# Optimization experiments

Hardware: AMD Instinct MI355X
Metric: run time of the kernel (lower is better)

Reference implementation:

```python
"""Hybrid decoder trunk: interleaved MoBA block-sparse attention / Conformer convolution layers, each followed by a PEER product-key expert channel mixer.

Inputs: x (BATCH, SEQ, D_MODEL) float32 plus learned parameters (see setup_inputs).
Output: (BATCH, SEQ, D_MODEL).
Layer i uses mixer (i mod 2): 0 -> MoBA attention with a shared T5 relative-position bias, 1 -> Conformer convolution module.
Every layer: x += mixer(rmsnorm(x)); x += peer(rmsnorm(x)). Final rmsnorm.
"""
import math
import jax, jax.numpy as jnp
from jax import lax

D_MODEL = 1024
BATCH = 4
SEQ = 8192
DEPTH = 2

N_MIXERS = 2
N_HEADS = 16
HEAD_DIM = D_MODEL // N_HEADS
MOBA_BLOCK = 256
MOBA_TOPK = 3
Q_CHUNK = 64
REL_BUCKETS = 32
REL_MAX_DIST = 128
CONV_WIDTH = 31
PEER_HEADS = 8
PEER_NKEYS = 128
PEER_NEXPERTS = PEER_NKEYS * PEER_NKEYS
PEER_KEY_DIM = 256
PEER_HALF = PEER_KEY_DIM // 2
PEER_TOPK = 16
PEER_CHUNK = 128
EPS = 1e-6
NEG = -1e30


def rmsnorm(x, g):
    xf = x.astype(jnp.float32)
    y = xf * lax.rsqrt(jnp.mean(xf * xf, axis=-1, keepdims=True) + EPS)
    return (y * g.astype(jnp.float32)).astype(x.dtype)


def layernorm(x, g, b):
    xf = x.astype(jnp.float32)
    mu = jnp.mean(xf, axis=-1, keepdims=True)
    var = jnp.mean(jnp.square(xf - mu), axis=-1, keepdims=True)
    y = (xf - mu) * lax.rsqrt(var + EPS)
    return (y * g.astype(jnp.float32) + b.astype(jnp.float32)).astype(x.dtype)


def t5_bucket(dist):
    """dist = q_pos - k_pos (int32); causal T5 bucketing into REL_BUCKETS buckets."""
    max_exact = REL_BUCKETS // 2
    d = jnp.maximum(dist, 0)
    df = jnp.maximum(d, 1).astype(jnp.float32)
    large = max_exact + (jnp.log(df / max_exact) / math.log(REL_MAX_DIST / max_exact)
                         * (REL_BUCKETS - max_exact)).astype(jnp.int32)
    large = jnp.minimum(large, REL_BUCKETS - 1)
    return jnp.where(d < max_exact, d, large)


def moba_attention(h, w_qkv, w_o, rel_bias):
    B, S, D = h.shape
    qkv = h @ w_qkv
    q, k, v = jnp.split(qkv, 3, axis=-1)
    to_heads = lambda t: t.reshape(B, S, N_HEADS, HEAD_DIM).transpose(0, 2, 1, 3)
    q, k, v = to_heads(q), to_heads(k), to_heads(v)
    nb = -(-S // MOBA_BLOCK)
    pad = nb * MOBA_BLOCK - S
    k = jnp.pad(k, ((0, 0), (0, 0), (0, pad), (0, 0)))
    v = jnp.pad(v, ((0, 0), (0, 0), (0, pad), (0, 0)))
    k_blocks = k.reshape(B, N_HEADS, nb, MOBA_BLOCK, HEAD_DIM)
    v_blocks = v.reshape(B, N_HEADS, nb, MOBA_BLOCK, HEAD_DIM)
    k_mean = jnp.mean(k_blocks.astype(jnp.float32), axis=3).astype(k.dtype)
    n_sel = min(MOBA_TOPK, nb)
    scale = HEAD_DIM ** -0.5
    b_ix = jnp.arange(B)[:, None, None, None]
    h_ix = jnp.arange(N_HEADS)[:, None, None, None]
    blk_pos = jnp.arange(MOBA_BLOCK, dtype=jnp.int32)
    n_chunks = S // Q_CHUNK

    def chunk(c):
        q0 = c * Q_CHUNK
        own = q0 // MOBA_BLOCK
        qc = lax.dynamic_slice_in_dim(q, q0, Q_CHUNK, axis=2)
        q_pos = q0 + jnp.arange(Q_CHUNK, dtype=jnp.int32)
        gate = jnp.einsum('bhqd,bhnd->bhqn', qc, k_mean).astype(jnp.float32)
        past = jnp.arange(nb) < own
        gate = jnp.where(past, gate, NEG)
        _, sel = lax.top_k(gate, n_sel)
        sel_valid = sel < own
        k_sel = k_blocks[b_ix, jnp.arange(N_HEADS)[None, :, None, None], sel]
        v_sel = v_blocks[b_ix, jnp.arange(N_HEADS)[None, :, None, None], sel]
        s_sel = jnp.einsum('bhqd,bhqnkd->bhqnk', qc, k_sel).astype(jnp.float32) * scale
        k_pos_sel = sel[..., None] * MOBA_BLOCK + blk_pos
        bucket_sel = t5_bucket(q_pos[None, None, :, None, None] - k_pos_sel)
        bias_sel = rel_bias[h_ix[None], bucket_sel].astype(jnp.float32)
        s_sel = jnp.where(sel_valid[..., None], s_sel + bias_sel, NEG)
        k_own = lax.dynamic_slice_in_dim(k, own * MOBA_BLOCK, MOBA_BLOCK, axis=2)
        v_own = lax.dynamic_slice_in_dim(v, own * MOBA_BLOCK, MOBA_BLOCK, axis=2)
        s_own = jnp.einsum('bhqd,bhkd->bhqk', qc, k_own).astype(jnp.float32) * scale
        dist_own = q_pos[:, None] - (own * MOBA_BLOCK + blk_pos)[None, :]
        bias_own = rel_bias[:, t5_bucket(dist_own)].astype(jnp.float32)
        s_own = jnp.where(dist_own >= 0, s_own + bias_own[None], NEG)
        logits = jnp.concatenate([s_own, s_sel.reshape(B, N_HEADS, Q_CHUNK, n_sel * MOBA_BLOCK)], axis=-1)
        p = jax.nn.softmax(logits, axis=-1)
        p_own = p[..., :MOBA_BLOCK].astype(v.dtype)
        p_sel = p[..., MOBA_BLOCK:].reshape(B, N_HEADS, Q_CHUNK, n_sel, MOBA_BLOCK).astype(v.dtype)
        return (jnp.einsum('bhqk,bhkd->bhqd', p_own, v_own)
                + jnp.einsum('bhqnk,bhqnkd->bhqd', p_sel, v_sel))

    outs = lax.map(chunk, jnp.arange(n_chunks, dtype=jnp.int32))
    o = outs.transpose(1, 0, 3, 2, 4).reshape(B, S, D)
    return o @ w_o


def conformer_conv(h, w_pw1, b_pw1, w_dw, b_dw, ln_g, ln_b, w_pw2, b_pw2):
    a = h @ w_pw1 + b_pw1
    val, gate = jnp.split(a, 2, axis=-1)
    u = val * jax.nn.sigmoid(gate)
    u = lax.conv_general_dilated(u, w_dw[:, None, :], window_strides=(1,),
                                 padding=[(CONV_WIDTH - 1, 0)],
                                 dimension_numbers=('NWC', 'WIO', 'NWC'),
                                 feature_group_count=D_MODEL) + b_dw
    u = jax.nn.silu(layernorm(u, ln_g, ln_b))
    return u @ w_pw2 + b_pw2


def peer(h, w_pq, sub_keys, expert_u, expert_v):
    B, S, D = h.shape
    T = B * S
    xt = h.reshape(T, D)
    q = (xt @ w_pq).reshape(T, PEER_HEADS, 2, PEER_HALF)
    s = jnp.einsum('thcd,hcnd->thcn', q, sub_keys).astype(jnp.float32)
    top_s, top_i = lax.top_k(s, PEER_TOPK)
    cand_s = top_s[:, :, 0, :, None] + top_s[:, :, 1, None, :]
    cand_i = top_i[:, :, 0, :, None] * PEER_NKEYS + top_i[:, :, 1, None, :]
    best_s, best_pos = lax.top_k(cand_s.reshape(T, PEER_HEADS, PEER_TOPK * PEER_TOPK), PEER_TOPK)
    experts = jnp.take_along_axis(cand_i.reshape(T, PEER_HEADS, PEER_TOPK * PEER_TOPK), best_pos, axis=-1)
    gates = jax.nn.softmax(best_s, axis=-1)
    nc = T // PEER_CHUNK

    def chunk(args):
        xc, ec, gc = args
        u = expert_u[ec]
        act = jax.nn.gelu(jnp.einsum('cd,chkd->chk', xc, u))
        w = gc.astype(xc.dtype) * act
        return jnp.einsum('chk,chkd->cd', w, expert_v[ec])

    out = lax.map(chunk, (xt.reshape(nc, PEER_CHUNK, D),
                          experts.reshape(nc, PEER_CHUNK, PEER_HEADS, PEER_TOPK),
                          gates.reshape(nc, PEER_CHUNK, PEER_HEADS, PEER_TOPK)))
    return out.reshape(B, S, D)


def setup_inputs(seed: int = 0) -> dict:
    key = jax.random.key(seed)
    ks = jax.random.split(key, 24)
    n_attn = (DEPTH + 1) // 2
    n_conv = DEPTH // 2
    D = D_MODEL
    nrm = lambda k, shape, s: jax.random.normal(k, shape, jnp.float32) * s
    return {
        "x": nrm(ks[0], (BATCH, SEQ, D), 1.0),
        "rel_bias": nrm(ks[1], (N_HEADS, REL_BUCKETS), 0.2),
        "norm_mix": 1.0 + nrm(ks[2], (DEPTH, D), 0.05),
        "norm_ffn": 1.0 + nrm(ks[3], (DEPTH, D), 0.05),
        "attn_w_qkv": nrm(ks[4], (n_attn, D, 3 * D), D ** -0.5),
        "attn_w_o": nrm(ks[5], (n_attn, D, D), D ** -0.5),
        "conv_w_pw1": nrm(ks[6], (n_conv, D, 2 * D), D ** -0.5),
        "conv_b_pw1": nrm(ks[7], (n_conv, 2 * D), 0.01),
        "conv_w_dw": nrm(ks[8], (n_conv, CONV_WIDTH, D), CONV_WIDTH ** -0.5),
        "conv_b_dw": nrm(ks[9], (n_conv, D), 0.01),
        "conv_ln_g": 1.0 + nrm(ks[10], (n_conv, D), 0.05),
        "conv_ln_b": nrm(ks[11], (n_conv, D), 0.01),
        "conv_w_pw2": nrm(ks[12], (n_conv, D, D), D ** -0.5),
        "conv_b_pw2": nrm(ks[13], (n_conv, D), 0.01),
        "peer_w_q": nrm(ks[14], (DEPTH, D, PEER_HEADS * PEER_KEY_DIM), D ** -0.5),
        "peer_sub_keys": nrm(ks[15], (DEPTH, PEER_HEADS, 2, PEER_NKEYS, PEER_HALF), PEER_HALF ** -0.5),
        "peer_u": nrm(ks[16], (DEPTH, PEER_NEXPERTS, D), D ** -0.5),
        "peer_v": nrm(ks[17], (DEPTH, PEER_NEXPERTS, D), (PEER_HEADS * PEER_TOPK) ** -0.5),
        "norm_final": 1.0 + nrm(ks[18], (D,), 0.05),
    }


def reference(x, rel_bias, norm_mix, norm_ffn, attn_w_qkv, attn_w_o,
              conv_w_pw1, conv_b_pw1, conv_w_dw, conv_b_dw, conv_ln_g, conv_ln_b,
              conv_w_pw2, conv_b_pw2, peer_w_q, peer_sub_keys, peer_u, peer_v, norm_final):
    for i in range(DEPTH):
        h = rmsnorm(x, norm_mix[i])
        j = i // N_MIXERS
        if i % N_MIXERS == 0:
            mix = moba_attention(h, attn_w_qkv[j], attn_w_o[j], rel_bias)
        else:
            mix = conformer_conv(h, conv_w_pw1[j], conv_b_pw1[j], conv_w_dw[j], conv_b_dw[j],
                                 conv_ln_g[j], conv_ln_b[j], conv_w_pw2[j], conv_b_pw2[j])
        x = x + mix
        h = rmsnorm(x, norm_ffn[i])
        x = x + peer(h, peer_w_q[i], peer_sub_keys[i], peer_u[i], peer_v[i])
    return rmsnorm(x, norm_final)
```

## Files before the change

kernel.hip:

```cpp
#include <hip/hip_runtime.h>
#include <hip/hip_cooperative_groups.h>
#include <cstdio>
#include <cstdint>
namespace cg = cooperative_groups;

constexpr int BATCH = 4, SEQ = 8192, DM = 1024, NTOK = BATCH * SEQ;
constexpr int NHEAD = 16, HD = 64, MBLK = 256, NBLK = SEQ / MBLK;
constexpr int CONVW = 31;
constexpr int PH = 8, PNK = 128, PKD = 256, PHALF = 128, PTOPK = 16, NEXP = PNK * PNK;
constexpr float EPS = 1e-6f;
constexpr float LOG2E = 1.4426950408889634f;
constexpr float QSCALE = 0.125f * LOG2E;

constexpr int LDS_WTAB = 163328;
__device__ __forceinline__ int fresh_tid() {
    extern __shared__ __attribute__((aligned(16))) unsigned char lds_base_[];
    const unsigned hw = (unsigned)__builtin_amdgcn_s_getreg((5 << 11) | 4) & 63u;
    const int wv = __builtin_amdgcn_readfirstlane((int)*(volatile __attribute__((address_space(3))) unsigned*)((__attribute__((address_space(3))) unsigned char*)lds_base_ + LDS_WTAB + 4 * hw));
    int ln; asm volatile("v_mbcnt_lo_u32_b32 %0, -1, 0\n\tv_mbcnt_hi_u32_b32 %0, -1, %0" : "=v"(ln));
    int t = (wv << 6) | ln; asm volatile("" : "+v"(t)); return t; }
__device__ __forceinline__ int fresh_zero() { int z = 0; asm volatile("" : "+s"(z)); return z; }
namespace pg8 {
#define PG8_LAS __attribute__((address_space(3)))
typedef unsigned short bf16_t;
// ... 218 lines not shown
            PG8_STAGE(PG8_SB(0, 1), b2 + hstep, voffB);
            PG8_WAIT_V(6); PG8_BAR; PG8_MMA(1, 1, At, B1); PG8_BAR;
            PG8_LDB(B0, 1, 0); PG8_SCHED; PG8_LDA(At, 1, 0); PG8_STAGE(PG8_SA(0, 1), a2 + hstep, voffA);
            PG8_WAIT_L(8); PG8_BAR; PG8_WAIT_L(0); PG8_MMA(0, 0, At, B0); PG8_BAR; PG8_SCHED;
            PG8_LDB(B1, 1, 1); PG8_STAGE(PG8_SB(1, 0), b3, voffB);
            PG8_BAR; PG8_WAIT_L(0); PG8_MMA(0, 1, At, B1); PG8_BAR;
            PG8_LDA(At, 1, 1); PG8_STAGE(PG8_SA(1, 0), a3, voffA);
            PG8_BAR; PG8_WAIT_L(0); PG8_MMA(1, 0, At, B0); PG8_BAR; PG8_SCHED;
            PG8_STAGE(PG8_SB(1, 1), b3 + hstep, voffB);
            PG8_WAIT_V(6); PG8_BAR; PG8_MMA(1, 1, At, B1); PG8_BAR;
            }
        }
        if constexpr (ALIGN_EPI) { if (wr == 0) PG8_BAR; }
        if constexpr (!Epi::AFTER_DRAIN) { E(acc, cur, wr, wc, fr, fq); S.done(cur); }
        if (!has_next) break;
#pragma unroll
        for (int a = 0; a < 2; ++a)
#pragma unroll
            for (int b = 0; b < 2; ++b)
#pragma unroll
                for (int m = 0; m < 4; ++m)
#pragma unroll
                    for (int n = 0; n < 2; ++n) acc[a][b][m][n] = (f32x4){0.f, 0.f, 0.f, 0.f};
        cur = nxt; cA = nA; cB = nB; ++ui;
        if constexpr (ALIGN_EPI) { if (wr == 1) PG8_BAR; }
    }
    PG8_WAIT_V(0);
    if constexpr (!ALIGN_EPI) { if (wr == 0) PG8_BAR; }
    PG8_BAR;
    if constexpr (Epi::AFTER_DRAIN) { E.fused(acc, cur, wr, wc, fr, fq, lds, wid, lane); S.done(cur); }
#undef PG8_SA
#undef PG8_SB
#undef PG8_STAGE
#undef PG8_LDA
#undef PG8_LDB
#undef PG8_MMA
#undef PG8_WAIT_V
#undef PG8_WAIT_L
#undef PG8_BAR
#undef PG8_SCHED
}
}

#define DUPMODE 0
#define DUPMASK 0
constexpr size_t MiB = 1u << 20;
constexpr size_t WS_WQK = 1 * MiB, WS_WV = 5 * MiB, WS_WO = 7 * MiB, WS_WPW1 = 9 * MiB, WS_WPW2 = 13 * MiB, WS_WPQ = 15 * MiB  , WS_SUBK = 23 * MiB  ;
constexpr size_t WS_KMEAN = 24 * MiB  , WS_KNMAX = 24 * MiB + 768 * 1024  , WS_RINV0 = 25 * MiB  , WS_RINV2 = 25 * MiB + 512 * 1024;
constexpr size_t WS_SLAB1 = 26 * MiB  , WS_SLAB3 = 28 * MiB, WS_SLAB2 = 30 * MiB  ;
constexpr size_t WS_CENSUS = 0  , WS_BAR = 4096  , WS_CTL_BYTES = 20480  ;
constexpr size_t WS_P8 = 32 * MiB  , WS_PSC = 96 * MiB  , WS_XQ = 64 * MiB  , WS_XS = 100 * MiB  ;
constexpr size_t WS_R0 = 160 * MiB  , WS_R1 = 224 * MiB  , WS_R2 = 288 * MiB  , WS_R3 = 352 * MiB  ;
constexpr size_t WS_WQ = 104 * MiB  , WS_WSC = 108 * MiB  ;
constexpr size_t WS_EXP = 416 * MiB  , WS_GATE = 424 * MiB  , WS_S2 = 440 * MiB  , WS_END = 504 * MiB;

constexpr int NWAVES = 8, NTHREADS = NWAVES * 64;
constexpr int LDS_BYTES = 163840;

#define LAS __attribute__((address_space(3)))
typedef unsigned short bf16;
typedef unsigned v4u __attribute__((ext_vector_type(4)));
typedef unsigned v2u __attribute__((ext_vector_type(2)));
typedef float f32x4 __attribute__((ext_vector_type(4)));
typedef float f32x2 __attribute__((ext_vector_type(2)));
typedef float f32x16 __attribute__((ext_vector_type(16)));
typedef short bf16x8 __attribute__((ext_vector_type(8)));
typedef __bf16 bf16x2v __attribute__((ext_vector_type(2)));

__device__ __forceinline__ unsigned f2bf(float f) { unsigned u = __builtin_bit_cast(unsigned, f); return (u + 0x7fffu + ((u >> 16) & 1u)) >> 16; }
__device__ __forceinline__ unsigned pk2(float lo, float hi) { return f2bf(lo) | (f2bf(hi) << 16); }
__device__ __forceinline__ unsigned cvtpk(float lo, float hi) { f32x2 v = {lo, hi}; bf16x2v b = __builtin_convertvector(v, bf16x2v); return __builtin_bit_cast(unsigned, b); }
__device__ __forceinline__ float bflo(unsigned w) { return __uint_as_float(w << 16); }
__device__ __forceinline__ float bfhi(unsigned w) { return __uint_as_float(w & 0xffff0000u); }
__device__ __forceinline__ float dot2bf(unsigned a, unsigned b, float c) { return __builtin_amdgcn_fdot2_f32_bf16(__builtin_bit_cast(bf16x2v, a), __builtin_bit_cast(bf16x2v, b), c, false); }
template <int CTRL> __device__ __forceinline__ float dppf(float x) { return __builtin_bit_cast(float, __builtin_amdgcn_mov_dpp(__builtin_bit_cast(int, x), CTRL, 0xf, 0xf, true)); }
template <int CTRL> __device__ __forceinline__ int dppi(int x) { return __builtin_amdgcn_mov_dpp(x, CTRL, 0xf, 0xf, true); }
__device__ __forceinline__ float wave_sum(float v) {
    v += dppf<0xB1>(v); v += dppf<0x4E>(v); v += dppf<0x141>(v); v += dppf<0x140>(v);
    { const auto s_ = __builtin_amdgcn_permlane16_swap(__float_as_uint(v), __float_as_uint(v), false, false); v = __uint_as_float(s_[0]) + __uint_as_float(s_[1]); }
    { const auto s_ = __builtin_amdgcn_permlane32_swap(__float_as_uint(v), __float_as_uint(v), false, false); v = __uint_as_float(s_[0]) + __uint_as_float(s_[1]); }
    return v;
}

struct Args {
    const float* x; const float* rel_bias; const float* norm_mix; const float* norm_ffn; const float* w_qkv; const float* w_o;
    const float* w_pw1; const float* b_pw1; const float* w_dw; const float* b_dw; const float* ln_g; const float* ln_b; const float* w_pw2; const float* b_pw2;
    const float* w_pq; const float* sub_keys; const float* peer_u; const float* peer_v; const float* norm_final;
    float* out; unsigned char* ws;
};

#define XB_TMO      128
#define XB_XCNT(j)  (256  + 64 * (j))
#define XB_XSUB(j)  (1280 + 64 * (j))
#define XB_XGEN(j)  (2304 + 64 * (j))
#define XB_TOP      3328
#define XB_TOPGEN   3392
#define XCD_BAR_WORDS 3456
#define XB_SPIN_CAP (1u << 18)

__device__ __forceinline__ unsigned xb_ld(unsigned* p)              { return __hip_atomic_load(p, __ATOMIC_RELAXED, __HIP_MEMORY_SCOPE_AGENT); }
__device__ __forceinline__ unsigned xb_add(unsigned* p, unsigned v) { return __hip_atomic_fetch_add(p, v, __ATOMIC_RELAXED, __HIP_MEMORY_SCOPE_AGENT); }
__device__ __forceinline__ unsigned xb_xcc_id() { return (unsigned)__builtin_amdgcn_s_getreg((3 << 11) | 20) & 0xFu; }
#define XB_SPIN(cond, bar) do { unsigned _sp = 0; while (cond) { __builtin_amdgcn_s_sleep(1); \
    if ((++_sp & 255u) == 0u) { if (xb_ld(&(bar)[XB_TMO])) break; if (_sp > XB_SPIN_CAP) { atomicAdd(&(bar)[XB_TMO], 1u); break; } } } } while (0)

struct XcdBarrier {
// ... 93 lines not shown
    for (int m0 = gw; m0 < NTOK; m0 += 2 * NGW) {
        f32x4 v[2][4]; int ms[2]; ms[0] = m0; ms[1] = (m0 + NGW < NTOK) ? m0 + NGW : m0;
#pragma unroll
        for (int q = 0; q < 2; ++q) { const f32x4* xr = (const f32x4*)(A.x + (size_t)ms[q] * DM) + lane;
#pragma unroll
            for (int j = 0; j < 4; ++j) v[q][j] = xr[64 * j]; }
#pragma unroll
        for (int q = 0; q < 2; ++q) { const int m = ms[q]; float s = 0.f;
#pragma unroll
            for (int j = 0; j < 4; ++j) s += (v[q][j].x * v[q][j].x + v[q][j].y * v[q][j].y) + (v[q][j].z * v[q][j].z + v[q][j].w * v[q][j].w);
            s = wave_sum(s);
            if (lane == 0) ((float*)(ws + WS_RINV0))[m] = 1.0f / sqrtf(s * (1.0f / DM) + EPS);
            v2u* o8 = (v2u*)((bf16*)(ws + WS_R0) + (size_t)m * DM) + lane;
#pragma unroll
            for (int j = 0; j < 4; ++j) { v2u w; w.x = pk2(v[q][j].x, v[q][j].y); w.y = pk2(v[q][j].z, v[q][j].w); o8[64 * j] = w; } }
    }
    const size_t gt = (size_t)gw * 64 + lane, NGT = (size_t)NGW * 64;
    for (size_t i = gt; i < (size_t)2 * PH * 2 * PNK * PHALF / 8; i += NGT) {
        const f32x4 a = *(const f32x4*)(A.sub_keys + i * 8), b = *(const f32x4*)(A.sub_keys + i * 8 + 4);
        v4u o; o.x = pk2(a.x, a.y); o.y = pk2(a.z, a.w); o.z = pk2(b.x, b.y); o.w = pk2(b.z, b.w);
        *(v4u*)((bf16*)(ws + WS_SUBK) + i * 8) = o;
    }
}

__device__ __forceinline__ void convert_table_rows(const Args& A, unsigned char* ws, int r0, int lane) {
    f32x4 a[8][4];
#pragma unroll
    for (int q = 0; q < 8; ++q) { const int rr = r0 + q; const int e = rr & (NEXP - 1), tbl = (rr >> 14) & 1, layer = rr >> 15;
        const float* src = (tbl ? A.peer_v : A.peer_u) + ((size_t)layer * NEXP + e) * DM + lane * 16;
#pragma unroll
        for (int j = 0; j < 4; ++j) a[q][j] = *(const f32x4*)(src + 4 * j); }
#pragma unroll
    for (int q = 0; q < 8; ++q) { const int rr = r0 + q; const int e = rr & (NEXP - 1), tbl = (rr >> 14) & 1, layer = rr >> 15;
        if (!tbl) { const float* gain = A.norm_ffn + layer * 1024 + lane * 16;
#pragma unroll
            for (int j = 0; j < 4; ++j) a[q][j] *= *(const f32x4*)(gain + 4 * j); }
        float scale; v2u o;
        {
            float ss = 0.f;
#pragma unroll
            for (int j = 0; j < 4; ++j) ss += (a[q][j].x * a[q][j].x + a[q][j].y * a[q][j].y) + (a[q][j].z * a[q][j].z + a[q][j].w * a[q][j].w);
            ss = wave_sum(ss); const float rms = sqrtf(ss * (1.0f / 1024.0f));
            scale = rms > 0.f ? 0.35f * rms : 1.0f; const float inv = 1.0f / scale; o.x = 0u; o.y = 0u;
#pragma unroll
            for (int j = 0; j < 4; ++j)
#pragma unroll
                for (int i = 0; i < 4; ++i) { int qv = (int)rintf(a[q][j][i] * inv); qv = qv > 7 ? 7 : (qv < -7 ? -7 : qv); const int k = 4 * j + i;
                    if (k < 8) o.x |= ((unsigned)qv & 15u) << (4 * k); else o.y |= ((unsigned)qv & 15u) << (4 * (k - 8)); }
        }
        *(v2u*)(ws + WS_P8 + ((size_t)((layer * 2 + tbl) * 4 + (lane >> 4)) * NEXP + e) * 128 + (lane & 15) * 8) = o;
        if (lane == 0) ((float*)(ws + WS_PSC))[(layer * 2 + tbl) * NEXP + e] = scale; }
}

__device__ __forceinline__ void kstats_item(const bf16* KB, float* kmean, float* knmax, int item, int lane) {
    const bf16* base = KB + (size_t)item * 8 * 2048 + lane * 8;
    float cs[32]; float nmax = 0.f;
#pragma unroll
    for (int i = 0; i < 32; ++i) cs[i] = 0.f;
    for (int t = 0; t < 8; ++t) { float ss = 0.f;
#pragma unroll
        for (int ks = 0; ks < 4; ++ks) { const v4u w = *(const v4u*)(base + (size_t)t * 2048 + ks * 512);
            const float e0 = bflo(w.x), e1 = bfhi(w.x), e2 = bflo(w.y), e3 = bfhi(w.y), e4 = bflo(w.z), e5 = bfhi(w.z), e6 = bflo(w.w), e7 = bfhi(w.w);
            cs[8 * ks + 0] += e0; cs[8 * ks + 1] += e1; cs[8 * ks + 2] += e2; cs[8 * ks + 3] += e3; cs[8 * ks + 4] += e4; cs[8 * ks + 5] += e5; cs[8 * ks + 6] += e6; cs[8 * ks + 7] += e7;
            ss += ((e0 * e0 + e1 * e1) + (e2 * e2 + e3 * e3)) + ((e4 * e4 + e5 * e5) + (e6 * e6 + e7 * e7)); }
        ss += __shfl_xor(ss, 32); nmax = fmaxf(nmax, ss); }
#pragma unroll
    for (int o = 1; o < 32; o <<= 1) { nmax = fmaxf(nmax, __shfl_xor(nmax, o));
#pragma unroll
        for (int i = 0; i < 32; ++i) cs[i] += __shfl_xor(cs[i], o); }
    if ((lane & 31) == 0) { const int hh = lane >> 5; float* dst = kmean + (size_t)item * 64;
#pragma unroll
        for (int ks = 0; ks < 4; ++ks) { *(f32x4*)(dst + 16 * ks + 8 * hh) = (f32x4){cs[8 * ks] * (1.f / 256.f), cs[8 * ks + 1] * (1.f / 256.f), cs[8 * ks + 2] * (1.f / 256.f), cs[8 * ks + 3] * (1.f / 256.f)};
            *(f32x4*)(dst + 16 * ks + 8 * hh + 4) = (f32x4){cs[8 * ks + 4] * (1.f / 256.f), cs[8 * ks + 5] * (1.f / 256.f), cs[8 * ks + 6] * (1.f / 256.f), cs[8 * ks + 7] * (1.f / 256.f)}; } }
    if (lane == 0) knmax[item] = nmax;
}

__device__ const unsigned char T5_BUCKET[128] = {0, 1, 2, 3, 4, 5, 6, 7, 8, 9, 10, 11, 12, 13, 14, 15, 16, 16, 16, 17, 17, 18, 18, 18, 19, 19, 19, 20, 20, 20, 20, 21, 21, 21, 21, 22, 22, 22, 22, 22, 23, 23, 23, 23, 23, 23, 24, 24, 24, 24, 24, 24, 25, 25, 25, 25, 25, 25, 25, 26, 26, 26, 26, 26, 26, 26, 26, 27, 27, 27, 27, 27, 27, 27, 27, 27, 27, 28, 28, 28, 28, 28, 28, 28, 28, 28, 28, 29, 29, 29, 29, 29, 29, 29, 29, 29, 29, 29, 29, 30, 30, 30, 30, 30, 30, 30, 30, 30, 30, 30, 30, 30, 30, 31, 31, 31, 31, 31, 31, 31, 31, 31, 31, 31, 31, 31, 31, 31};
constexpr int AT_RS = 528;
constexpr int AT_OS = 0  , AT_LS = 135168  , AT_MQ = 139264  ;
constexpr int AT_SEL = 140288  , AT_CNT = 141312  , AT_LIST = 141568  , AT_ITEMS = 149760  , AT_BIAS = 150016  ;
constexpr int AT_KMEAN = 0  , AT_END = 150544;

#define AT_STEP(P, Q, T) do { \
    const int tk_ = ((T) + 2 < ntile) ? (T) + 2 : ntile - 1, tv_ = ((T) + 1 < ntile) ? (T) + 1 : ntile - 1; \
    if (MODE == 1) { _Pragma("unroll") for (int ks = 0; ks < 4; ++ks) kf[Q][ks] = kf[P][ks]; _Pragma("unroll") for (int s = 0; s < 2; ++s) _Pragma("unroll") for (int dt = 0; dt < 2; ++dt) vf[Q][s][dt] = vf[P][s][dt]; (void)tk_; (void)tv_; } else { \
    _Pragma("unroll") for (int ks = 0; ks < 4; ++ks) kf[Q][ks] = *(const bf16x8*)(kbase + (size_t)tk_ * 2048 + ks * 512); \
    _Pragma("unroll") for (int s = 0; s < 2; ++s) _Pragma("unroll") for (int dt = 0; dt < 2; ++dt) vf[Q][s][dt] = *(const bf16x8*)(vbase + (size_t)(2 * tv_ + s) * 1024 + dt * 512); } \
    sa[Q] = __builtin_amdgcn_mfma_f32_32x32x16_bf16(kf[P][0], qf[0], cin, 0, 0, 0); \
    _Pragma("unroll") for (int ks = 1; ks < 4; ++ks) sa[Q] = __builtin_amdgcn_mfma_f32_32x32x16_bf16(kf[P][ks], qf[ks], sa[Q], 0, 0, 0); \
    float p[16]; \
    if (MODE == 2) { _Pragma("unroll") for (int i = 0; i < 16; ++i) p[i] = sa[P][i]; } else \
    if (cbias) { _Pragma("unroll") for (int i = 0; i < 16; ++i) p[i] = __builtin_amdgcn_exp2f(sa[P][i]); } \
    else { const int kp0 = kvb * 256 + 32 * (T) + 4 * hh; \
        _Pragma("unroll") for (int i = 0; i < 16; ++i) { const int dist = qpos - (kp0 + (i & 3) + 8 * (i >> 2)); const int dc = dist < 0 ? 0 : (dist > 128 ? 128 : dist); \
            const float ev = __builtin_amdgcn_exp2f(sa[P][i] + biasT[dc]); p[i] = dist < 0 ? 0.f : ev; } } \
    _Pragma("unroll") for (int i = 0; i < 8; ++i) l2 += (f32x2){p[2 * i], p[2 * i + 1]}; \
    bf16x8 pf[2]; \
    _Pragma("unroll") for (int s = 0; s < 2; ++s) { v4u w; w.x = cvtpk(p[8 * s + 0], p[8 * s + 1]); w.y = cvtpk(p[8 * s + 2], p[8 * s + 3]); w.z = cvtpk(p[8 * s + 4], p[8 * s + 5]); w.w = cvtpk(p[8 * s + 6], p[8 * s + 7]); pf[s] = __builtin_bit_cast(bf16x8, w); } \
    _Pragma("unroll") for (int s = 0; s < 2; ++s) { o0 = __builtin_amdgcn_mfma_f32_32x32x16_bf16(vf[P][s][0], pf[s], o0, 0, 0, 0); o1 = __builtin_amdgcn_mfma_f32_32x32x16_bf16(vf[P][s][1], pf[s], o1, 0, 0, 0); } \
} while (0)
template <int MODE> __device__ __forceinline__ void attn_item(unsigned char* lds, const bf16* QH, const bf16* KB, const bf16* VB, int bh, int own, unsigned item, int lane) {
    float* lsl = (float*)(lds + AT_LS); const float* Mq = (const float*)(lds + AT_MQ);
    const unsigned* cnt = (const unsigned*)(lds + AT_CNT); const unsigned char* lists = lds + AT_LIST; const float* biasT = (const float*)(lds + AT_BIAS);
    const int r = lane & 31, hh = lane >> 5;
    const int j = (int)(item >> 16), a0 = (int)(item & 0xffff);
    const bool is_own = (j == 0xff);
    const int kvb = is_own ? own : j; const int ntile = is_own ? (a0 + 1) : 8;
    int ql; bool valid = true;
    if (is_own) ql = 32 * a0 + r;
    else { const int idx = a0 + r; valid = idx < (int)cnt[j]; ql = lists[j * 256 + (valid ? idx : a0)]; }
    const bf16* qrow = QH + ((size_t)bh * 8192 + own * 256 + ql) * 64 + hh * 8;
    bf16x8 qf[4];
#pragma unroll
    for (int ks = 0; ks < 4; ++ks) qf[ks] = *(const bf16x8*)(qrow + ks * 16);
    const int qpos = own * 256 + ql;
    const bool cbias = (kvb + 2 <= own);
    const float cval = (cbias ? biasT[128] : 0.f) - Mq[ql];
    f32x16 cin;
#pragma unroll
    for (int i = 0; i < 16; ++i) cin[i] = cval;
    asm volatile("" : "+v"(cin));
    const bf16* kbase = KB + ((size_t)(bh * 256 + kvb * 8)) * 2048 + lane * 8;
    const bf16* vbase = VB + ((size_t)(bh * 512 + kvb * 16)) * 1024 + r * 16 + hh * 8;
    f32x16 o0 = {}, o1 = {}; f32x2 l2 = {0.f, 0.f};
    bf16x8 kf[2][4], vf[2][2][2]; f32x16 sa[2];
    { bf16x8 k0[4];
#pragma unroll
      for (int ks = 0; ks < 4; ++ks) k0[ks] = *(const bf16x8*)(kbase + ks * 512);
      const int tn1 = ntile > 1 ? 1 : 0;
#pragma unroll
      for (int ks = 0; ks < 4; ++ks) kf[0][ks] = *(const bf16x8*)(kbase + (size_t)tn1 * 2048 + ks * 512);
#pragma unroll
      for (int s = 0; s < 2; ++s)
#pragma unroll
          for (int dt = 0; dt < 2; ++dt) vf[0][s][dt] = *(const bf16x8*)(vbase + (size_t)s * 1024 + dt * 512);
      sa[0] = __builtin_amdgcn_mfma_f32_32x32x16_bf16(k0[0], qf[0], cin, 0, 0, 0);
#pragma unroll
      for (int ks = 1; ks < 4; ++ks) sa[0] = __builtin_amdgcn_mfma_f32_32x32x16_bf16(k0[ks], qf[ks], sa[0], 0, 0, 0); }
    for (int t = 0; t < ntile; t += 2) {
        AT_STEP(0, 1, t);
        if (t + 1 < ntile) AT_STEP(1, 0, t + 1);
        else { sa[0] = sa[1];
#pragma unroll
            for (int ks = 0; ks < 4; ++ks) kf[0][ks] = kf[1][ks];
#pragma unroll
            for (int s = 0; s < 2; ++s)
#pragma unroll
                for (int dt = 0; dt < 2; ++dt) vf[0][s][dt] = vf[1][s][dt]; }
    }
    float lsum = l2.x + l2.y; lsum += __shfl_xor(lsum, 32);
    if (valid) {
        int slot = 0;
        if (!is_own) { const unsigned sw = *(const unsigned*)(lds + AT_SEL + ql * 4); slot = ((sw & 0xffu) == (unsigned)j) ? 1 : ((((sw >> 8) & 0xffu) == (unsigned)j) ? 2 : 3); }
        unsigned char* orow = lds + AT_OS + ql * AT_RS + slot * 128 + 8 * hh;
#pragma unroll
        for (int i4 = 0; i4 < 4; ++i4) {
            v2u w0, w1; w0.x = cvtpk(o0[4 * i4], o0[4 * i4 + 1]); w0.y = cvtpk(o0[4 * i4 + 2], o0[4 * i4 + 3]); w1.x = cvtpk(o1[4 * i4], o1[4 * i4 + 1]); w1.y = cvtpk(o1[4 * i4 + 2], o1[4 * i4 + 3]);
            *(v2u*)(orow + 16 * i4) = w0; *(v2u*)(orow + 64 + 16 * i4) = w1; }
        if (hh == 0) lsl[ql * 4 + slot] = lsum;
    }
}
#undef AT_STEP

#define TOP3_INSERT(G, JB) do { if ((G) > v2) { if ((G) > v1) { v2 = v1; j2 = j1; if ((G) > v0) { v1 = v0; j1 = j0; v0 = (G); j0 = (JB); } else { v1 = (G); j1 = (JB); } } else { v2 = (G); j2 = (JB); } } } while (0)
__device__ __forceinline__ void attn_unit(const Args& A, unsigned char* ws, unsigned char* lds, int b, int h, int own, int tid, int wave, int lane) {
    const bf16* QH = (const bf16*)(ws + WS_R1); const bf16* KB = (const bf16*)(ws + WS_R2); const bf16* VB = (const bf16*)(ws + WS_R3); bf16* O = (bf16*)(ws + WS_S2);
    const float* kmean = (const float*)(ws + WS_KMEAN); const float* knmax = (const float*)(ws + WS_KNMAX);
    const float* lsl = (const float*)(lds + AT_LS); float* Mq = (float*)(lds + AT_MQ); unsigned char* sel = lds + AT_SEL;
    unsigned* cnt = (unsigned*)(lds + AT_CNT); unsigned char* lists = lds + AT_LIST; unsigned* items = (unsigned*)(lds + AT_ITEMS); float* biasT = (float*)(lds + AT_BIAS); float* kmL = (float*)(lds + AT_KMEAN);
    const int bh = b * 16 + h;
    const int q = tid >> 1, half = tid & 1;
    for (int rep1_ = 0; rep1_ < 1 + ((DUPMASK >> 21) & 1); ++rep1_) {
    if (rep1_) __syncthreads();
    float qv[64];
    { const bf16* qrow = QH + ((size_t)bh * 8192 + own * 256 + q) * 64;
#pragma unroll
      for (int c = 0; c < 8; ++c) { const v4u w = *(const v4u*)(qrow + c * 8);
          qv[8 * c + 0] = bflo(w.x); qv[8 * c + 1] = bfhi(w.x); qv[8 * c + 2] = bflo(w.y); qv[8 * c + 3] = bfhi(w.y); qv[8 * c + 4] = bflo(w.z); qv[8 * c + 5] = bfhi(w.z); qv[8 * c + 6] = bflo(w.w); qv[8 * c + 7] = bfhi(w.w); } }
    for (int i = tid; i < own * 64; i += NTHREADS) kmL[i] = kmean[(size_t)bh * 2048 + i];
    if (tid <= 128) { const int bk = tid >= 113 ? 31 : (int)T5_BUCKET[tid]; biasT[tid] = A.rel_bias[h * 32 + bk] * LOG2E; }
    if (tid < 34) cnt[tid] = 0u;
    float kn2 = 0.f; for (int jb = 0; jb <= own; ++jb) kn2 = fmaxf(kn2, knmax[bh * 32 + jb]);
    float bmax = A.rel_bias[h * 32];
    for (int i = 1; i < 32; ++i) bmax = fmaxf(bmax, A.rel_bias[h * 32 + i]);
    __syncthreads();
    { float qq = 0.f;
#pragma unroll
      for (int d = 0; d < 64; ++d) qq += qv[d] * qv[d];
      const int jm = (own + 1) >> 1, jlo = half ? jm : 0, jhi = half ? own : jm;
      float v0 = -3.0e38f, v1 = -3.0e38f, v2 = -3.0e38f; int j0 = 0xff, j1 = 0xff, j2 = 0xff;
      for (int jb = jlo; jb < jhi; ++jb) {
          const f32x4* km = (const f32x4*)(kmL + jb * 64); float g = 0.f;
#pragma unroll
          for (int c = 0; c < 16; ++c) { const f32x4 k4 = km[c]; g += (qv[4 * c] * k4.x + qv[4 * c + 1] * k4.y) + (qv[4 * c + 2] * k4.z + qv[4 * c + 3] * k4.w); }
          TOP3_INSERT(g, jb);
      }
      const float pv0 = __shfl_xor(v0, 1), pv1 = __shfl_xor(v1, 1), pv2 = __shfl_xor(v2, 1); const int pj0 = __shfl_xor(j0, 1), pj1 = __shfl_xor(j1, 1), pj2 = __shfl_xor(j2, 1);
      if (half == 0) {
          if (pj0 != 0xff) TOP3_INSERT(pv0, pj0);
          if (pj1 != 0xff) TOP3_INSERT(pv1, pj1);
          if (pj2 != 0xff) TOP3_INSERT(pv2, pj2);
          Mq[q] = sqrtf(qq * kn2) * 1.02f + bmax * LOG2E;
          *(unsigned*)(sel + q * 4) = (unsigned)j0 | ((unsigned)j1 << 8) | ((unsigned)j2 << 16) | 0xff000000u;
          if (j0 != 0xff) lists[j0 * 256 + atomicAdd(&cnt[j0], 1u)] = (unsigned char)q;
          if (j1 != 0xff) lists[j1 * 256 + atomicAdd(&cnt[j1], 1u)] = (unsigned char)q;
          if (j2 != 0xff) lists[j2 * 256 + atomicAdd(&cnt[j2], 1u)] = (unsigned char)q;
      }
    }
    __syncthreads();
    if (wave == 0) {
        const int c = (lane < own) ? (int)cnt[lane] : 0; const int n = (c + 31) >> 5; int pre = n;
#pragma unroll
        for (int o = 1; o < 32; o <<= 1) { const int v = __shfl_up(pre, o); if ((lane & 31) >= o) pre += v; }
        const int tot = __shfl(pre, 31); const int start = pre - n;
        if (lane < 32) for (int k = 0; k < n; ++k) items[start + k] = ((unsigned)lane << 16) | (unsigned)(32 * k);
        if (lane >= 32 && lane < 40) items[tot + (lane - 32)] = (0xffu << 16) | (unsigned)(7 - (lane - 32));
        if (lane == 0) { cnt[32] = (unsigned)(tot + 8); cnt[33] = 0u; }
    }
    __syncthreads();
    }
    const int nitems = (int)cnt[32];
#if (DUPMASK >> 20) & 1
    for (;;) {
        int it = 0; if (lane == 0) it = (int)atomicAdd(&cnt[33], 1u); it = __builtin_amdgcn_readfirstlane(it);
        if (it >= nitems) break;
        attn_item<DUPMODE>(lds, QH, KB, VB, bh, own, items[it], lane);
    }
    __syncthreads();
    if (tid == 0) cnt[33] = 0u;
    __syncthreads();
#endif
    for (;;) {
        int it = 0; if (lane == 0) it = (int)atomicAdd(&cnt[33], 1u); it = __builtin_amdgcn_readfirstlane(it);
        if (it >= nitems) break;
        attn_item<0>(lds, QH, KB, VB, bh, own, items[it], lane);
    }
    __syncthreads();
    { const int row = tid >> 1, half = tid & 1; const int nsl = 1 + (own < 3 ? own : 3);
      float acc[32]; float l = 0.f;
#pragma unroll
      for (int i = 0; i < 32; ++i) acc[i] = 0.f;
      for (int s = 0; s < nsl; ++s) { l += lsl[row * 4 + s]; const v4u* src = (const v4u*)(lds + AT_OS + row * AT_RS + s * 128 + 64 * half);
#pragma unroll
          for (int c = 0; c < 4; ++c) { const v4u w = src[c]; acc[8 * c] += bflo(w.x); acc[8 * c + 1] += bfhi(w.x); acc[8 * c + 2] += bflo(w.y); acc[8 * c + 3] += bfhi(w.y); acc[8 * c + 4] += bflo(w.z); acc[8 * c + 5] += bfhi(w.z); acc[8 * c + 6] += bflo(w.w); acc[8 * c + 7] += bfhi(w.w); } }
      const float inv = 1.0f / l;
      bf16* dst = O + ((size_t)(b * 8192 + own * 256 + row)) * 1024 + h * 64 + 32 * half;
#pragma unroll
      for (int c = 0; c < 4; ++c) { v4u w; w.x = cvtpk(acc[8 * c] * inv, acc[8 * c + 1] * inv); w.y = cvtpk(acc[8 * c + 2] * inv, acc[8 * c + 3] * inv); w.z = cvtpk(acc[8 * c + 4] * inv, acc[8 * c + 5] * inv); w.w = cvtpk(acc[8 * c + 6] * inv, acc[8 * c + 7] * inv);
          *(v4u*)(dst + 8 * c) = w; } }
    __syncthreads();
}
// ... 383 lines not shown
          p[0] += __shfl_xor(p[0], 2); p[0] += __shfl_xor(p[0], 1);
          if ((lane & 3) == 0) st[part * 16 + (lane >> 2)] = p[0]; }
        __syncthreads();
        const f32x4 g4 = *(const f32x4*)(ln_g + c0), b4 = *(const f32x4*)(ln_b + c0);
#pragma unroll
        for (int o4 = 0; o4 < 2; ++o4) {
            f32x4 sa = {0.f, 0.f, 0.f, 0.f}, sb = {0.f, 0.f, 0.f, 0.f};
#pragma unroll
            for (int q = 0; q < 4; ++q) { sa += *(const f32x4*)(st + q * 16 + 8 * o4); sb += *(const f32x4*)(st + q * 16 + 8 * o4 + 4); }
            const float s1[4] = {sa.x, sa.z, sb.x, sb.z}, s2[4] = {sa.y, sa.w, sb.y, sb.w};
#pragma unroll
            for (int k = 0; k < 4; ++k) { const int o = 4 * o4 + k; const float mu = s1[k] * (1.0f / 1024.0f); const float var = s2[k] * (1.0f / 1024.0f) - mu * mu; const float rs = 1.0f / sqrtf(fmaxf(var, 0.f) + EPS);
                const f32x4 z = (acc[o] - mu) * rs * g4 + b4; f32x4 y;
#pragma unroll
                for (int i = 0; i < 4; ++i) y[i] = z[i] * __builtin_amdgcn_rcpf(1.0f + __builtin_amdgcn_exp2f(-LOG2E * z[i]));
                v2u wv; wv.x = cvtpk(y.x, y.y); wv.y = cvtpk(y.z, y.w);
                *(v2u*)(CV + (size_t)(tok0 + o) * 1024 + c0) = wv; }
        }
    }
    __syncthreads();
}
#undef CV_LOAD
#undef CV_USE

#ifndef PHASE_HI
#define PHASE_HI 99
#endif
#define REP(id) for (int rep_ = 0; rep_ < 1 + ((DUPMASK >> (id)) & 1); ++rep_)
__global__ void __launch_bounds__(NTHREADS, 2) fwd_megakernel(Args A) {
    extern __shared__ __attribute__((aligned(16))) unsigned char lds[];
    cg::grid_group grid = cg::this_grid();
    LAS unsigned char* lds3 = (LAS unsigned char*)lds;
    const int G = gridDim.x, bx = blockIdx.x;
#define PH_BEGIN const int tid = fresh_tid(), lane = tid & 63, wave = __builtin_amdgcn_readfirstlane(tid >> 6); const int gw = bx * NWAVES + wave, NGW = G * NWAVES; unsigned char* ws = A.ws + fresh_zero(); (void)lane; (void)gw; (void)NGW; (void)ws;

    if ((threadIdx.x & 63) == 0) *(volatile unsigned*)(lds + LDS_WTAB + 4 * ((unsigned)__builtin_amdgcn_s_getreg((5 << 11) | 4) & 63u)) = threadIdx.x >> 6;
    if (threadIdx.x == 0) { *(volatile unsigned*)(lds + LDS_XCC + 8) = 0u; *(volatile unsigned*)(lds + LDS_XCC + 12) = 0u; }
    __syncthreads();
    (void)xcd_barrier_post((unsigned*)(A.ws + WS_BAR), (volatile LAS unsigned*)(lds3 + LDS_XCC + 8));
#define GRID_BAR() do { XcdBarrier b_; b_.bar = (unsigned*)(A.ws + fresh_zero() + WS_BAR); b_.x = xb_xcc_id(); b_.st = (volatile LAS unsigned*)(lds3 + LDS_XCC + 8); xcd_barrier(b_); } while (0)
    if (threadIdx.x == 0) { const unsigned xcc = (unsigned)__builtin_amdgcn_s_getreg((3 << 11) | 20) & 0xFu; *(unsigned*)(lds + LDS_XCC) = xcc; *(unsigned*)(lds + LDS_XCC + 4) = atomicAdd((unsigned*)(A.ws + WS_CENSUS) + xcc, 1u); }
    __syncthreads();
    REP(0) { PH_BEGIN p0_prologue(A, lds3, gw, NGW, wave, lane); }
    GRID_BAR();
    if (PHASE_HI < 1) return;
    REP(1) { PH_BEGIN pg8::Gemm g{(bf16*)(ws + WS_R0), (const bf16*)(ws + WS_WQK), NTOK, 2048, 1024}; pg8::StaticOrder S; S.init(NTOK, 2048, G, bx);
      pg8::EpiQK E{(bf16*)(ws + WS_R1), (bf16*)(ws + WS_R2), (const float*)(ws + WS_RINV0)};
      pg8::gemm_phase<pg8::EpiQK, pg8::StaticOrder, true, true>(lds3, g, S, E); }
    __syncthreads();
    REP(1) { PH_BEGIN pg8::Gemm g{(const bf16*)(ws + WS_WV), (bf16*)(ws + WS_R0), 1024, NTOK, 1024}; pg8::StaticOrder S; S.init(1024, NTOK, G, bx);
      pg8::EpiVT E{(bf16*)(ws + WS_R3), (const float*)(ws + WS_RINV0)};
      pg8::gemm_phase<pg8::EpiVT, pg8::StaticOrder, true, true>(lds3, g, S, E); }
    GRID_BAR();
    REP(2) { PH_BEGIN for (int it = gw; it < BATCH * NHEAD * NBLK; it += NGW) kstats_item((const bf16*)(ws + WS_R2), (float*)(ws + WS_KMEAN), (float*)(ws + WS_KNMAX), it, lane); }
    GRID_BAR();
    if (PHASE_HI < 2) return;
    REP(3) { PH_BEGIN const XcdInfo xi = xcd_info((const unsigned*)(ws + WS_CENSUS), lds);
      const int nbh = (64 - xi.idx + xi.nx - 1) / xi.nx;
      unsigned* ctr = (unsigned*)(ws + WS_ATTQ) + 16 * xi.idx;
      if (xi.rank < TBL_WGS) {
        for (;;) {
          if (tid == 0) *(volatile unsigned*)(lds + LDS_ATTQ) = __hip_atomic_fetch_add((unsigned*)(ws + WS_TBLQ), 1u, __ATOMIC_RELAXED, __HIP_MEMORY_SCOPE_AGENT);
          __syncthreads();
          const int ch = (int)*(volatile unsigned*)(lds + LDS_ATTQ);
          __syncthreads();
          if (ch >= 4 * NEXP / 64) break;
          convert_table_rows(A, ws, ch * 64 + wave * 8, lane);
        }
      }
      for (;;) {
        if (tid == 0) *(volatile unsigned*)(lds + LDS_ATTQ) = __hip_atomic_fetch_add(ctr, 1u, __ATOMIC_RELAXED, __HIP_MEMORY_SCOPE_AGENT);
        __syncthreads();
        const int q = (int)*(volatile unsigned*)(lds + LDS_ATTQ);
        if (q >= nbh * 32) break;
        const int sidx = q >> 5, pos = q & 31; const int bh = xi.idx + sidx * xi.nx; const int own = 31 - pos;
        attn_unit(A, ws, lds, bh >> 4, bh & 15, own, tid, wave, lane);
      } }
    GRID_BAR();
    if (PHASE_HI < 3) return;
    REP(4) { PH_BEGIN pg8::Gemm g{(bf16*)(ws + WS_S2), (const bf16*)(ws + WS_WO), NTOK, 1024, 1024}; pg8::StaticOrder S; S.init(NTOK, 1024, G, bx);
      pg8::EpiRes E{(const bf16*)(ws + WS_R0), (bf16*)(ws + WS_R1), (unsigned*)(ws + WS_XQ), (float*)(ws + WS_XS), (float*)(ws + WS_SLAB1), nullptr};
      pg8::gemm_phase<pg8::EpiRes, pg8::StaticOrder, true, true>(lds3, g, S, E); }
    GRID_BAR();
    if (PHASE_HI < 4) return;
#pragma unroll 1
    for (int layer = 0; layer < 2; ++layer) {
        REP(5) { PH_BEGIN pg8::Gemm g{(bf16*)(ws + WS_R1), (const bf16*)(ws + WS_WPQ + (size_t)layer * 4 * MiB), NTOK, 2048, 1024}; pg8::StaticOrder S; S.init(NTOK, 2048, G, bx);
          pg8::EpiScale E{(bf16*)(ws + WS_R2), 2048, nullptr, nullptr, (DUPMODE == 3) && rep_ == 0};
          pg8::gemm_phase<pg8::EpiScale, pg8::StaticOrder, true, true>(lds3, g, S, E); }
        GRID_BAR();
        if (PHASE_HI < 5) return;
        REP(6) { PH_BEGIN const int h = bx & 7;
          topk_stage_keys(lds, (const bf16*)(ws + WS_SUBK) + (size_t)layer * (PH * 2 * PNK * PHALF) + (size_t)h * (2 * PNK * PHALF), tid);
          __syncthreads();
          for (int tt = bx >> 3; tt < NTOK / 256; tt += G >> 3) topk_wave(lds, (const bf16*)(ws + WS_R2), (const float*)(ws + (layer == 0 ? WS_SLAB1 : WS_SLAB3)), (unsigned short*)(ws + WS_EXP), (float*)(ws + WS_GATE), tt * 256 + wave * 32, h, wave, lane);
          __syncthreads(); }
        GRID_BAR();
        if (PHASE_HI < 6) return;
        REP(7) { PH_BEGIN const XcdInfo xi = xcd_info((const unsigned*)(ws + WS_CENSUS), lds);
          peer_u_pass(ws + WS_P8 + (size_t)(layer * 2 + 0) * PSL * NEXP * 128, (const unsigned short*)(ws + WS_EXP), (const unsigned*)(ws + WS_XQ), (const float*)(ws + WS_XS), (bf16*)(ws + WS_R2), xi, wave, lane); }
        GRID_BAR();
        REP(8) { PH_BEGIN peer_w_pass((const bf16*)(ws + WS_R2), (const unsigned short*)(ws + WS_EXP), (const float*)(ws + WS_GATE), (unsigned*)(ws + WS_WQ), (float*)(ws + WS_WSC), (const float*)(ws + (layer == 0 ? WS_SLAB1 : WS_SLAB3)),
                               (const float*)(ws + WS_PSC) + (layer * 2 + 0) * NEXP, (const float*)(ws + WS_PSC) + (layer * 2 + 1) * NEXP, gw, NGW, lane); }
        GRID_BAR();
#if (DUPMASK >> 23) & 1
        for (int k_ = 0; k_ < 10; ++k_) GRID_BAR();
#endif
// ... 48 lines not shown
```

Before: 2.246 ms.

## Compute MoBA block-gating scores with MFMA using split-bf16 key means

The kstats phase now also writes block key means as hi/lo bf16 pairs in an MFMA-fragment layout. The attention gating step then scores queries against block means with 32x32x16 bf16 MFMAs, instead of per-thread scalar dot products over LDS-staged fp32 means. This removes the scalar FMA loop and the LDS staging of kmean, at the cost of extra global writes and an approximate split-bf16 product. The query operand is rounded to bf16, which could change top-3 selection on near ties.

```diff
diff --git a/kernel.hip b/kernel.hip
--- a/kernel.hip
+++ b/kernel.hip
@@ -294,6 +294,7 @@
 constexpr size_t WS_P8 = 32 * MiB  , WS_PSC = 96 * MiB  , WS_XQ = 64 * MiB  , WS_XS = 100 * MiB  ;
 constexpr size_t WS_R0 = 160 * MiB  , WS_R1 = 224 * MiB  , WS_R2 = 288 * MiB  , WS_R3 = 352 * MiB  ;
 constexpr size_t WS_WQ = 104 * MiB  , WS_WSC = 108 * MiB  ;
+constexpr size_t WS_KMF = 110 * MiB  ;
 constexpr size_t WS_EXP = 416 * MiB  , WS_GATE = 424 * MiB  , WS_S2 = 440 * MiB  , WS_END = 504 * MiB;
 
 constexpr int NWAVES = 8, NTHREADS = NWAVES * 64;
@@ -493,7 +494,7 @@
         if (lane == 0) ((float*)(ws + WS_PSC))[(layer * 2 + tbl) * NEXP + e] = scale; }
 }
 
-__device__ __forceinline__ void kstats_item(const bf16* KB, float* kmean, float* knmax, int item, int lane) {
+__device__ __forceinline__ void kstats_item(const bf16* KB, float* kmean, bf16* kmf, float* knmax, int item, int lane) {
     const bf16* base = KB + (size_t)item * 8 * 2048 + lane * 8;
     float cs[32]; float nmax = 0.f;
 #pragma unroll
@@ -513,6 +514,15 @@
 #pragma unroll
         for (int ks = 0; ks < 4; ++ks) { *(f32x4*)(dst + 16 * ks + 8 * hh) = (f32x4){cs[8 * ks] * (1.f / 256.f), cs[8 * ks + 1] * (1.f / 256.f), cs[8 * ks + 2] * (1.f / 256.f), cs[8 * ks + 3] * (1.f / 256.f)};
             *(f32x4*)(dst + 16 * ks + 8 * hh + 4) = (f32x4){cs[8 * ks + 4] * (1.f / 256.f), cs[8 * ks + 5] * (1.f / 256.f), cs[8 * ks + 6] * (1.f / 256.f), cs[8 * ks + 7] * (1.f / 256.f)}; } }
+    if ((lane & 31) == 0) { const int bhk = item >> 5, blk = item & 31;
+#pragma unroll
+        for (int ks = 0; ks < 4; ++ks) { float m8[8]; unsigned hi[4], lo[4];
+#pragma unroll
+            for (int j = 0; j < 8; ++j) m8[j] = cs[8 * ks + j] * (1.f / 256.f);
+#pragma unroll
+            for (int j = 0; j < 4; ++j) { hi[j] = cvtpk(m8[2 * j], m8[2 * j + 1]); lo[j] = cvtpk(m8[2 * j] - bflo(hi[j]), m8[2 * j + 1] - bfhi(hi[j])); }
+            bf16* dh = kmf + ((size_t)((bhk * 2 + 0) * 4 + ks) * 64 + (lane + blk)) * 8; bf16* dl = kmf + ((size_t)((bhk * 2 + 1) * 4 + ks) * 64 + (lane + blk)) * 8;
+            *(v4u*)dh = (v4u){hi[0], hi[1], hi[2], hi[3]}; *(v4u*)dl = (v4u){lo[0], lo[1], lo[2], lo[3]}; } }
     if (lane == 0) knmax[item] = nmax;
 }
 
@@ -610,15 +620,13 @@
     const float* lsl = (const float*)(lds + AT_LS); float* Mq = (float*)(lds + AT_MQ); unsigned char* sel = lds + AT_SEL;
     unsigned* cnt = (unsigned*)(lds + AT_CNT); unsigned char* lists = lds + AT_LIST; unsigned* items = (unsigned*)(lds + AT_ITEMS); float* biasT = (float*)(lds + AT_BIAS); float* kmL = (float*)(lds + AT_KMEAN);
     const int bh = b * 16 + h;
-    const int q = tid >> 1, half = tid & 1;
     for (int rep1_ = 0; rep1_ < 1 + ((DUPMASK >> 21) & 1); ++rep1_) {
     if (rep1_) __syncthreads();
-    float qv[64];
-    { const bf16* qrow = QH + ((size_t)bh * 8192 + own * 256 + q) * 64;
-#pragma unroll
-      for (int c = 0; c < 8; ++c) { const v4u w = *(const v4u*)(qrow + c * 8);
-          qv[8 * c + 0] = bflo(w.x); qv[8 * c + 1] = bfhi(w.x); qv[8 * c + 2] = bflo(w.y); qv[8 * c + 3] = bfhi(w.y); qv[8 * c + 4] = bflo(w.z); qv[8 * c + 5] = bfhi(w.z); qv[8 * c + 6] = bflo(w.w); qv[8 * c + 7] = bfhi(w.w); } }
-    for (int i = tid; i < own * 64; i += NTHREADS) kmL[i] = kmean[(size_t)bh * 2048 + i];
+    const int r = lane & 31, hh = lane >> 5, q = wave * 32 + r;
+    bf16x8 qf[4], kh[4], kl[4];
+    { const bf16* qrow = QH + ((size_t)bh * 8192 + own * 256 + q) * 64 + 8 * hh; const bf16* kf = (const bf16*)(ws + WS_KMF) + (size_t)bh * 4096 + lane * 8;
+#pragma unroll
+      for (int ks = 0; ks < 4; ++ks) { qf[ks] = *(const bf16x8*)(qrow + 16 * ks); kh[ks] = *(const bf16x8*)(kf + ks * 512); kl[ks] = *(const bf16x8*)(kf + 2048 + ks * 512); } }
     if (tid <= 128) { const int bk = tid >= 113 ? 31 : (int)T5_BUCKET[tid]; biasT[tid] = A.rel_bias[h * 32 + bk] * LOG2E; }
     if (tid < 34) cnt[tid] = 0u;
     float kn2 = 0.f; for (int jb = 0; jb <= own; ++jb) kn2 = fmaxf(kn2, knmax[bh * 32 + jb]);
@@ -627,17 +635,21 @@
     __syncthreads();
     { float qq = 0.f;
 #pragma unroll
-      for (int d = 0; d < 64; ++d) qq += qv[d] * qv[d];
-      const int jm = (own + 1) >> 1, jlo = half ? jm : 0, jhi = half ? own : jm;
+      for (int ks = 0; ks < 4; ++ks)
+#pragma unroll
+          for (int j = 0; j < 4; ++j) { const unsigned w_ = __builtin_bit_cast(v4u, qf[ks])[j]; const float x0 = bflo(w_), x1 = bfhi(w_); qq += x0 * x0 + x1 * x1; }
+      qq += __shfl_xor(qq, 32);
+      f32x16 sa = {};
+#pragma unroll
+      for (int ks = 0; ks < 4; ++ks) sa = __builtin_amdgcn_mfma_f32_32x32x16_bf16(kh[ks], qf[ks], sa, 0, 0, 0);
+#pragma unroll
+      for (int ks = 0; ks < 4; ++ks) sa = __builtin_amdgcn_mfma_f32_32x32x16_bf16(kl[ks], qf[ks], sa, 0, 0, 0);
+      asm volatile("" : "+v"(sa));
       float v0 = -3.0e38f, v1 = -3.0e38f, v2 = -3.0e38f; int j0 = 0xff, j1 = 0xff, j2 = 0xff;
-      for (int jb = jlo; jb < jhi; ++jb) {
-          const f32x4* km = (const f32x4*)(kmL + jb * 64); float g = 0.f;
-#pragma unroll
-          for (int c = 0; c < 16; ++c) { const f32x4 k4 = km[c]; g += (qv[4 * c] * k4.x + qv[4 * c + 1] * k4.y) + (qv[4 * c + 2] * k4.z + qv[4 * c + 3] * k4.w); }
-          TOP3_INSERT(g, jb);
-      }
-      const float pv0 = __shfl_xor(v0, 1), pv1 = __shfl_xor(v1, 1), pv2 = __shfl_xor(v2, 1); const int pj0 = __shfl_xor(j0, 1), pj1 = __shfl_xor(j1, 1), pj2 = __shfl_xor(j2, 1);
-      if (half == 0) {
+#pragma unroll
+      for (int i = 0; i < 16; ++i) { const int jb = (i & 3) + 8 * (i >> 2) + 4 * hh; const float g = sa[i]; if (jb < own) TOP3_INSERT(g, jb); }
+      const float pv0 = __shfl_xor(v0, 32), pv1 = __shfl_xor(v1, 32), pv2 = __shfl_xor(v2, 32); const int pj0 = __shfl_xor(j0, 32), pj1 = __shfl_xor(j1, 32), pj2 = __shfl_xor(j2, 32);
+      if (hh == 0) {
           if (pj0 != 0xff) TOP3_INSERT(pv0, pj0);
           if (pj1 != 0xff) TOP3_INSERT(pv1, pj1);
           if (pj2 != 0xff) TOP3_INSERT(pv2, pj2);
@@ -1127,7 +1139,7 @@
       pg8::EpiVT E{(bf16*)(ws + WS_R3), (const float*)(ws + WS_RINV0)};
       pg8::gemm_phase<pg8::EpiVT, pg8::StaticOrder, true, true>(lds3, g, S, E); }
     GRID_BAR();
-    REP(2) { PH_BEGIN for (int it = gw; it < BATCH * NHEAD * NBLK; it += NGW) kstats_item((const bf16*)(ws + WS_R2), (float*)(ws + WS_KMEAN), (float*)(ws + WS_KNMAX), it, lane); }
+    REP(2) { PH_BEGIN for (int it = gw; it < BATCH * NHEAD * NBLK; it += NGW) kstats_item((const bf16*)(ws + WS_R2), (float*)(ws + WS_KMEAN), (bf16*)(ws + WS_KMF), (float*)(ws + WS_KNMAX), it, lane); }
     GRID_BAR();
     if (PHASE_HI < 2) return;
     REP(3) { PH_BEGIN const XcdInfo xi = xcd_info((const unsigned*)(ws + WS_CENSUS), lds);
```

Result: faster. 2.201 ms (-2.0%).
